# Kernel tuning notes

Measured on AMD Instinct MI355X. Metric: run time of the kernel, lower is better.

The kernel has to match this reference:

```python
"""One-layer hybrid decoder trunk: parallel sliding-window GQA (with sinks) and HGRN2 branches, merged by per-channel sigmoid gates.

Inputs:
  x          (BATCH, SEQ, D_MODEL) float32 residual stream
  positions  (BATCH, SEQ) int32 token positions (rotary)
  per-layer parameters stacked on a leading DEPTH axis, plus a trunk-level
  HGRN2 lower-bound table (DEPTH + 1, HGRN_FORGET_WIDTH) and a final norm gain.
Output:
  (BATCH, SEQ, D_MODEL) final-RMSNorm'd residual stream.
"""
import jax, jax.numpy as jnp
from jax import lax
import numpy as np

D_MODEL = 2048
BATCH = 2
SEQ = 16384
DEPTH = 1

ATTN_HEADS = 16
ATTN_KV_HEADS = 4
ATTN_HEAD_DIM = 64
ATTN_GROUP = ATTN_HEADS // ATTN_KV_HEADS
ATTN_WIDTH = ATTN_HEADS * ATTN_HEAD_DIM
KV_WIDTH = ATTN_KV_HEADS * ATTN_HEAD_DIM
WINDOW = 128
ATTN_BLOCK = 128
ROPE_THETA = 10000.0

HGRN_WIDTH = D_MODEL // 2
HGRN_EXPAND = 128
HGRN_HEADS = HGRN_WIDTH // HGRN_EXPAND
HGRN_KEY_DIM = HGRN_EXPAND
HGRN_VALUE_DIM = HGRN_WIDTH // HGRN_HEADS
HGRN_FORGET_WIDTH = HGRN_HEADS * HGRN_KEY_DIM
HGRN_CHUNK = 64

NORM_EPS = 1e-6

IN_SPLITS = (
    ATTN_WIDTH,
    KV_WIDTH,
    KV_WIDTH,
    ATTN_WIDTH,
    HGRN_FORGET_WIDTH,
    HGRN_FORGET_WIDTH,
    HGRN_WIDTH,
    HGRN_WIDTH,
    D_MODEL,
    D_MODEL,
)
IN_WIDTH = int(sum(IN_SPLITS))
SPLIT_POINTS = tuple(int(s) for s in np.cumsum(IN_SPLITS)[:-1])


def rms_norm(x, gain):
    xf = x.astype(jnp.float32)
    y = xf * lax.rsqrt(jnp.mean(xf * xf, axis=-1, keepdims=True) + NORM_EPS)
    return (y * gain.astype(jnp.float32)).astype(x.dtype)


def rotary(x, positions):
    half = x.shape[-1] // 2
    inv_freq = ROPE_THETA ** (-jnp.arange(half, dtype=jnp.float32) / half)
    ang = positions.astype(jnp.float32)[..., None] * inv_freq
    cos = jnp.cos(ang)[:, :, None, :]
    sin = jnp.sin(ang)[:, :, None, :]
    xf = x.astype(jnp.float32)
    x1, x2 = xf[..., :half], xf[..., half:]
    return jnp.concatenate([x1 * cos - x2 * sin, x2 * cos + x1 * sin], axis=-1).astype(x.dtype)


def sliding_window_attention(q, k, v, sinks):
    B, T = q.shape[0], q.shape[1]
    nb = T // ATTN_BLOCK
    qb = q.reshape(B, nb, ATTN_BLOCK, ATTN_KV_HEADS, ATTN_GROUP, ATTN_HEAD_DIM)

    def with_prev(a):
        ab = a.reshape(B, nb, ATTN_BLOCK, ATTN_KV_HEADS, ATTN_HEAD_DIM)
        prev = jnp.pad(ab[:, :-1], ((0, 0), (1, 0), (0, 0), (0, 0), (0, 0)))
        return jnp.concatenate([prev, ab], axis=2)

    kb, vb = with_prev(k), with_prev(v)
    scores = jnp.einsum('bnqhgd,bnkhd->bnhgqk', qb, kb).astype(jnp.float32) * (ATTN_HEAD_DIM ** -0.5)
    q_pos = jnp.arange(ATTN_BLOCK)[:, None] + ATTN_BLOCK
    k_pos = jnp.arange(2 * ATTN_BLOCK)[None, :]
    rel = q_pos - k_pos
    band = (rel >= 0) & (rel < WINDOW)
    has_prev = (jnp.arange(nb) > 0)[:, None, None] | (k_pos >= ATTN_BLOCK)[None]
    mask = band[None] & has_prev
    scores = jnp.where(mask[None, :, None, None], scores, -jnp.inf)
    sink = jnp.broadcast_to(
        sinks.astype(jnp.float32).reshape(1, 1, ATTN_KV_HEADS, ATTN_GROUP, 1, 1),
        scores.shape[:-1] + (1,))
    probs = jax.nn.softmax(jnp.concatenate([scores, sink], axis=-1), axis=-1)[..., :-1]
    out = jnp.einsum('bnhgqk,bnkhd->bnqhgd', probs.astype(v.dtype), vb)
    return out.reshape(B, T, ATTN_WIDTH)


def hgrn2_chunked(q, k, v, log_f):
    B, T, H, dk = q.shape
    dv = v.shape[-1]
    nc = T // HGRN_CHUNK

    def to_chunks(a):
        return a.reshape(B, nc, HGRN_CHUNK, H, a.shape[-1]).transpose(1, 0, 2, 3, 4)

    qc, kc, vc = to_chunks(q), to_chunks(k), to_chunks(v)
    bc = jnp.cumsum(to_chunks(log_f), axis=2)
    causal = jnp.tril(jnp.ones((HGRN_CHUNK, HGRN_CHUNK), dtype=bool))[None, :, :, None, None]

    def step(S, inp):
        qt, kt, vt, bt = inp
        diff = bt[:, :, None] - bt[:, None, :]
        decay = jnp.exp(jnp.where(causal, diff, -jnp.inf))
        scores = jnp.einsum('bthd,bshd,btshd->bhts', qt, kt, decay)
        o_intra = jnp.einsum('bhts,bshv->bthv', scores, vt)
        o_inter = jnp.einsum('bthd,bhdv->bthv', qt * jnp.exp(bt), S)
        b_last = bt[:, -1]
        k_dec = kt * jnp.exp(b_last[:, None] - bt)
        S_new = jnp.exp(b_last)[..., None] * S + jnp.einsum('bshd,bshv->bhdv', k_dec, vt)
        return S_new, o_intra + o_inter

    S0 = jnp.zeros((B, H, dk, dv), dtype=jnp.float32)
    _, o = lax.scan(step, S0, (qc, kc, vc, bc))
    return o.transpose(1, 0, 2, 3, 4).reshape(B, T, H, dv)


def setup_inputs(seed: int = 0) -> dict:
    key = jax.random.key(seed)
    ks = jax.random.split(key, 11)
    f32 = jnp.float32
    x = jax.random.normal(ks[0], (BATCH, SEQ, D_MODEL), f32)
    positions = jnp.broadcast_to(jnp.arange(SEQ, dtype=jnp.int32), (BATCH, SEQ))
    norm_gain = 1.0 + 0.02 * jax.random.normal(ks[1], (DEPTH, D_MODEL), f32)
    w_in = jax.random.normal(ks[2], (DEPTH, D_MODEL, IN_WIDTH), f32) * D_MODEL ** -0.5
    attn_sinks = 0.5 * jax.random.normal(ks[3], (DEPTH, ATTN_HEADS), f32)
    hgrn_lower_bounds = 0.1 * jax.random.normal(ks[4], (DEPTH + 1, HGRN_FORGET_WIDTH), f32)
    hgrn_norm_gain = 1.0 + 0.02 * jax.random.normal(ks[5], (DEPTH, HGRN_HEADS, HGRN_VALUE_DIM), f32)
    w_attn_out = jax.random.normal(ks[6], (DEPTH, ATTN_WIDTH, D_MODEL), f32) * ATTN_WIDTH ** -0.5
    w_hgrn_out = jax.random.normal(ks[7], (DEPTH, HGRN_WIDTH, D_MODEL), f32) * HGRN_WIDTH ** -0.5
    w_o = jax.random.normal(ks[8], (DEPTH, D_MODEL, D_MODEL), f32) * D_MODEL ** -0.5
    final_norm_gain = 1.0 + 0.02 * jax.random.normal(ks[9], (D_MODEL,), f32)
    return {"x": x, "positions": positions, "norm_gain": norm_gain, "w_in": w_in,
            "attn_sinks": attn_sinks, "hgrn_lower_bounds": hgrn_lower_bounds,
            "hgrn_norm_gain": hgrn_norm_gain, "w_attn_out": w_attn_out,
            "w_hgrn_out": w_hgrn_out, "w_o": w_o, "final_norm_gain": final_norm_gain}


def reference(x, positions, norm_gain, w_in, attn_sinks, hgrn_lower_bounds, hgrn_norm_gain,
              w_attn_out, w_hgrn_out, w_o, final_norm_gain):
    B, T = x.shape[0], x.shape[1]
    lower_bounds = jnp.cumsum(jax.nn.softmax(hgrn_lower_bounds.astype(jnp.float32), axis=0), axis=0)
    for l in range(DEPTH):
        h = rms_norm(x, norm_gain[l])
        proj = h @ w_in[l]
        (aq, ak, av, a_gate, hq, hf, hi, h_gate, m_attn, m_hgrn) = jnp.split(proj, SPLIT_POINTS, axis=-1)

        aq = rotary(aq.reshape(B, T, ATTN_HEADS, ATTN_HEAD_DIM), positions)
        ak = rotary(ak.reshape(B, T, ATTN_KV_HEADS, ATTN_HEAD_DIM), positions)
        av = av.reshape(B, T, ATTN_KV_HEADS, ATTN_HEAD_DIM)
        attn = sliding_window_attention(aq, ak, av, attn_sinks[l])
        y_attn = (attn * jax.nn.silu(a_gate)) @ w_attn_out[l]

        lb = lower_bounds[l]
        hf32 = hf.astype(jnp.float32)
        forget = lb + (1.0 - lb) * jax.nn.sigmoid(hf32)
        log_f = jnp.log(forget)
        k_in = (1.0 - lb) * jax.nn.sigmoid(-hf32)
        q_r = jax.nn.silu(hq.astype(jnp.float32)) * (HGRN_KEY_DIM ** -0.5)
        heads_k = (B, T, HGRN_HEADS, HGRN_KEY_DIM)
        o = hgrn2_chunked(q_r.reshape(heads_k), k_in.reshape(heads_k),
                          hi.astype(jnp.float32).reshape(B, T, HGRN_HEADS, HGRN_VALUE_DIM),
                          log_f.reshape(heads_k))
        o = rms_norm(o, hgrn_norm_gain[l]).reshape(B, T, HGRN_WIDTH).astype(x.dtype)
        y_hgrn = (o * jax.nn.silu(h_gate)) @ w_hgrn_out[l]

        merged = jax.nn.sigmoid(m_attn) * y_attn + jax.nn.sigmoid(m_hgrn) * y_hgrn
        x = x + merged @ w_o[l]
    return rms_norm(x, final_norm_gain)
```

## Files before the change

kernel.hip:

```cpp
#include <hip/hip_runtime.h>
#include <hip/hip_cooperative_groups.h>
#include <cstdio>
namespace cg = cooperative_groups;

#define LAS __attribute__((address_space(3)))
typedef unsigned short bf16_t;
typedef short bf16x8 __attribute__((ext_vector_type(8)));
typedef float f32x4 __attribute__((ext_vector_type(4)));
typedef float f32x2 __attribute__((ext_vector_type(2)));
typedef unsigned u32x4 __attribute__((ext_vector_type(4)));
typedef unsigned u32x2 __attribute__((ext_vector_type(2)));

constexpr int NB = 2, NT = 16384, NTOK = NB * NT, DM = 2048, INW = 10752;
constexpr int OQ = 0, OKK = 1024, OV = 1280, OAG = 1536, OHQ = 2560, OHF = 3584, OHI = 4608, OHG = 5632, OMA = 6656, OMH = 8704;
constexpr int NCHUNK = NT / 64;
constexpr int NHU = NB * 8 * NCHUNK;
constexpr int NAU = NB * (NT / 128) * 4;

constexpr size_t WS_HA = 0;
constexpr size_t WS_WIN = WS_HA + (size_t)NTOK * DM * 2;
constexpr size_t WS_WAO = WS_WIN + (size_t)INW * DM * 2;
constexpr size_t WS_WHO = WS_WAO + (size_t)DM * 1024 * 2;
constexpr size_t WS_WO = WS_WHO + (size_t)DM * 1024 * 2;
constexpr size_t WS_PROJ = WS_WO + (size_t)DM * DM * 2;
constexpr size_t WS_ROPE = WS_PROJ + (size_t)NTOK * INW * 2;
constexpr size_t WS_AATT = WS_ROPE + (size_t)NTOK * 32 * 8;
constexpr size_t WS_AHGR = WS_AATT + (size_t)NTOK * 1024 * 2;
constexpr size_t WS_DTOT = WS_AHGR + (size_t)NTOK * 1024 * 2;
constexpr size_t WS_RSS = WS_DTOT + (size_t)NHU * 128 * 4;
constexpr size_t WS_END = WS_RSS + (size_t)NTOK * 32 * 4;

struct Params {
    const float* x; const int* pos; const float* norm_gain; const float* w_in; const float* sinks; const float* lbt;
    const float* hgain; const float* w_ao; const float* w_ho; const float* w_o; const float* fgain;
    float* out; unsigned char* ws;
};

__constant__ float c_inv_freq[32] = {
    1.0f, 0.749894261f, 0.562341332f, 0.421696514f, 0.316227764f, 0.237137377f, 0.177827939f, 0.133352131f, 0.100000001f, 0.0749894157f,
    0.0562341325f, 0.0421696529f, 0.0316227749f, 0.0237137377f, 0.0177827943f, 0.0133352149f, 0.00999999978f, 0.00749894185f,
    0.00562341325f, 0.00421696482f, 0.00316227763f, 0.00237137359f, 0.00177827943f, 0.00133352145f, 0.00100000005f, 0.000749894243f,
    0.000562341302f, 0.000421696517f, 0.000316227757f, 0.00023713737f, 0.00017782794f, 0.00013335215f};

__device__ __forceinline__ float bf2f(bf16_t b) { return __uint_as_float(((unsigned)b) << 16); }
__device__ __forceinline__ float bflo(unsigned w) { return __uint_as_float(w << 16); }
__device__ __forceinline__ float bfhi(unsigned w) { return __uint_as_float(w & 0xffff0000u); }
__device__ __forceinline__ unsigned cvt_pk_bf16(float lo, float hi) { unsigned r; asm volatile("v_cvt_pk_bf16_f32 %0, %1, %2" : "=v"(r) : "v"(lo), "v"(hi)); return r; }
__device__ __forceinline__ float fast_rcp(float x) { return __builtin_amdgcn_rcpf(x); }
__device__ __forceinline__ float sigmoidf_(float v) { return fast_rcp(1.0f + __expf(-v)); }
__device__ __forceinline__ float wave_sum(float v) {
#pragma unroll
    for (int o = 32; o > 0; o >>= 1) v += __shfl_xor(v, o);
    return v;
}
__device__ __forceinline__ bf16x8 mk8(unsigned a, unsigned b, unsigned c, unsigned d) { u32x4 w; w.x = a; w.y = b; w.z = c; w.w = d; return __builtin_bit_cast(bf16x8, w); }

namespace pg8 {
constexpr int BM = 256, BK = 64, HALF = 128, HTB = HALF * BK * 2, STAGE_BYTES = 8 * HTB, NXCD = 8, WGM = 8;
__host__ __device__ __forceinline__ int lds_byte(int r, int c) { const int st = (r >> 4) * 2 + (c >> 5), rr = r & 15, cc = c & 31, ob = rr * 64 + cc * 2; return st * 1024 + (ob ^ (((ob >> 9) & 1) << 5)); }
__host__ __device__ __forceinline__ void stage_rc(int b, int& R, int& C) { const int st = b / 1024, sb = b % 1024, swz = sb ^ (((sb >> 9) & 1) << 5); R = (st >> 1) * 16 + swz / 64; C = (st & 1) * 32 + (swz % 64) / 2; }
__host__ __device__ __forceinline__ int perm32(int rho) { const int n = rho >> 4, i = rho & 15; return 8 * (i >> 2) + 4 * n + (i & 3); }

struct Unit { int pm, pn, kind; };
struct Gemm { const bf16_t* A0; const bf16_t* B0; const bf16_t* A1; const bf16_t* B1; int M, N, K; };

struct StaticOrder {
    int nM, nN, nwg, G, c, dual, R, reps;
    __device__ void init(int M, int N, int G_, int c_, int dual_, int reps_ = 1) { nM = M / BM; nN = N / BM; nwg = nM * nN; G = G_; c = c_; dual = dual_; R = (nwg + G - 1) / G; reps = reps_; }
    __device__ bool next(int i, Unit& u) const {
        if (i >= reps * (R << dual)) return false;
        const int it = (i >> dual) % R;
        const long L = (long)it * G + c; if (L >= nwg) return false;
        int wgid = (int)L; { const int q = nwg / NXCD, r = nwg % NXCD, xcd = wgid % NXCD, off = wgid / NXCD; wgid = (xcd < r ? xcd * (q + 1) : r * (q + 1) + (xcd - r) * q) + off; }
        const int nig = WGM * nN, gid = wgid / nig, fm = gid * WGM, gsz = (nM - fm) < WGM ? (nM - fm) : WGM;
        u.pm = fm + ((wgid % nig) % gsz); u.pn = (wgid % nig) / gsz; u.kind = i & dual; return true;
    }
};

template <class Epi>
__device__ __forceinline__ void gemm_phase(LAS unsigned char* lds, const Gemm g, const StaticOrder& S, const Epi& E) {
    const int tid = threadIdx.x, wid = __builtin_amdgcn_readfirstlane(tid >> 6), lane = tid & 63, wr = wid >> 2, wc = wid & 3, fr = lane & 15, fq = lane >> 4;
    const int K = g.K, nt = K / BK;
    unsigned voffA[2], voffB[2];
#pragma unroll
    for (int i = 0; i < 2; ++i) { int R, C; stage_rc(tid * 16 + i * 8192, R, C); const int Rb = Epi::PERM ? ((R & ~31) + perm32(R & 31)) : R;
        voffA[i] = (unsigned)(R * K + C) * 2u; voffB[i] = (unsigned)(Rb * K + C) * 2u; }
    const size_t kstep = (size_t)(BK * 2);
    const size_t hstep = (size_t)HALF * K * 2;
    const size_t tstep = 2 * hstep;
    const unsigned ldsw = (unsigned)wid * 1024u;
    const int aoff = lds_byte(wr * 64 + fr, fq * 8), boff = lds_byte(wc * 32 + fr, fq * 8);
#define PG8_SA(b, h) (((b) * 2 + (h)) * HTB)
#define PG8_SB(b, h) ((4 + (b) * 2 + (h)) * HTB)
#define PG8_STAGE(bufoff, gbase, voff) do { _Pragma("unroll") for (int _i = 0; _i < 2; ++_i) \
        __builtin_amdgcn_global_load_lds((const unsigned*)((const char*)(gbase) + (voff)[_i]), (LAS unsigned*)(lds + (bufoff) + ldsw + _i * 8192), 16, 0, 0); } while (0)
#define PG8_LDA(dst, b, h) do { _Pragma("unroll") for (int m = 0; m < 4; ++m) _Pragma("unroll") for (int k = 0; k < 2; ++k) dst[m][k] = *(const LAS bf16x8*)(lds + PG8_SA(b, h) + aoff + m * 2048 + k * 1024); } while (0)
#define PG8_LDB(dst, b, h) do { _Pragma("unroll") for (int n = 0; n < 2; ++n) _Pragma("unroll") for (int k = 0; k < 2; ++k) dst[n][k] = *(const LAS bf16x8*)(lds + PG8_SB(b, h) + boff + n * 2048 + k * 1024); } while (0)
#define PG8_MMA(ai, bj, At, Bt) do { __builtin_amdgcn_s_setprio(1); _Pragma("unroll") for (int m = 0; m < 4; ++m) _Pragma("unroll") for (int n = 0; n < 2; ++n) _Pragma("unroll") for (int k = 0; k < 2; ++k) \
        acc[ai][bj][m][n] = __builtin_amdgcn_mfma_f32_16x16x32_bf16(Bt[n][k], At[m][k], acc[ai][bj][m][n], 0, 0, 0); __builtin_amdgcn_s_setprio(0); } while (0)
#define PG8_WAIT_V(n) asm volatile("s_waitcnt vmcnt(" #n ")" ::: "memory")
#define PG8_WAIT_L(n) asm volatile("s_waitcnt lgkmcnt(" #n ")" ::: "memory")
#define PG8_BAR __builtin_amdgcn_s_barrier()
#define PG8_SCHED __builtin_amdgcn_sched_barrier(0)
    Unit cur, nxt; int ui = 0;
    if (!S.next(0, cur)) return;
    f32x4 acc[2][2][4][2];
#pragma unroll
    for (int a = 0; a < 2; ++a)
#pragma unroll
        for (int b = 0; b < 2; ++b)
#pragma unroll
            for (int m = 0; m < 4; ++m)
#pragma unroll
                for (int n = 0; n < 2; ++n) acc[a][b][m][n] = (f32x4){0.f, 0.f, 0.f, 0.f};
    bf16x8 At[4][2], B0[2][2], B1[2][2];
    const char* cA = (const char*)(cur.kind ? g.A1 : g.A0) + (size_t)cur.pm * tstep; const char* cB = (const char*)(cur.kind ? g.B1 : g.B0) + (size_t)cur.pn * tstep;
    PG8_STAGE(PG8_SB(0, 0), cB, voffB); PG8_STAGE(PG8_SA(0, 0), cA, voffA); PG8_STAGE(PG8_SB(0, 1), cB + hstep, voffB); PG8_STAGE(PG8_SA(0, 1), cA + hstep, voffA);
    if (wr == 1) PG8_BAR;
    PG8_WAIT_V(4); PG8_BAR;
    PG8_STAGE(PG8_SB(1, 0), cB + kstep, voffB); PG8_STAGE(PG8_SA(1, 0), cA + kstep, voffA); PG8_STAGE(PG8_SB(1, 1), cB + hstep + kstep, voffB);
    PG8_WAIT_V(6); PG8_BAR;
    for (;;) {
        const bool has_next = S.next(ui + 1, nxt);
        const char* nA = has_next ? (const char*)(nxt.kind ? g.A1 : g.A0) + (size_t)nxt.pm * tstep : cA; const char* nB = has_next ? (const char*)(nxt.kind ? g.B1 : g.B0) + (size_t)nxt.pn * tstep : cB;
        for (int t = 0; t < nt; t += 2) {
            const bool last = (t == nt - 2);
            const char* a1 = cA + (size_t)(t + 1) * kstep;
            const char* a2 = last ? nA : cA + (size_t)(t + 2) * kstep; const char* b2 = last ? nB : cB + (size_t)(t + 2) * kstep;
            const char* a3 = a2 + kstep; const char* b3 = b2 + kstep;
            PG8_LDB(B0, 0, 0); PG8_SCHED; PG8_LDA(At, 0, 0); PG8_STAGE(PG8_SA(1, 1), a1 + hstep, voffA);
            PG8_WAIT_L(8); PG8_BAR; PG8_WAIT_L(0); PG8_MMA(0, 0, At, B0); PG8_BAR; PG8_SCHED;
            PG8_LDB(B1, 0, 1); PG8_STAGE(PG8_SB(0, 0), b2, voffB);
            PG8_BAR; PG8_WAIT_L(0); PG8_MMA(0, 1, At, B1); PG8_BAR;
            PG8_LDA(At, 0, 1); PG8_STAGE(PG8_SA(0, 0), a2, voffA);
            PG8_BAR; PG8_WAIT_L(0); PG8_MMA(1, 0, At, B0); PG8_BAR; PG8_SCHED;
            PG8_STAGE(PG8_SB(0, 1), b2 + hstep, voffB);
            PG8_WAIT_V(6); PG8_BAR; PG8_MMA(1, 1, At, B1); PG8_BAR;
            PG8_LDB(B0, 1, 0); PG8_SCHED; PG8_LDA(At, 1, 0); PG8_STAGE(PG8_SA(0, 1), a2 + hstep, voffA);
            PG8_WAIT_L(8); PG8_BAR; PG8_WAIT_L(0); PG8_MMA(0, 0, At, B0); PG8_BAR; PG8_SCHED;
            PG8_LDB(B1, 1, 1); PG8_STAGE(PG8_SB(1, 0), b3, voffB);
            PG8_BAR; PG8_WAIT_L(0); PG8_MMA(0, 1, At, B1); PG8_BAR;
            PG8_LDA(At, 1, 1); PG8_STAGE(PG8_SA(1, 0), a3, voffA);
            PG8_BAR; PG8_WAIT_L(0); PG8_MMA(1, 0, At, B0); PG8_BAR; PG8_SCHED;
            PG8_STAGE(PG8_SB(1, 1), b3 + hstep, voffB);
            PG8_WAIT_V(6); PG8_BAR; PG8_MMA(1, 1, At, B1); PG8_BAR;
        }
        const bool keep = E(acc, cur, wr, wc, fr, fq);
        if (!has_next) break;
        if (!keep) {
#pragma unroll
            for (int a = 0; a < 2; ++a)
#pragma unroll
                for (int b = 0; b < 2; ++b)
#pragma unroll
                    for (int m = 0; m < 4; ++m)
#pragma unroll
                        for (int n = 0; n < 2; ++n) acc[a][b][m][n] = (f32x4){0.f, 0.f, 0.f, 0.f};
        }
        cur = nxt; cA = nA; cB = nB; ++ui;
    }
    PG8_WAIT_V(0);
    if (wr == 0) PG8_BAR;
    PG8_BAR;
#undef PG8_SA
#undef PG8_SB
#undef PG8_STAGE
#undef PG8_LDA
#undef PG8_LDB
#undef PG8_MMA
#undef PG8_WAIT_V
#undef PG8_WAIT_L
#undef PG8_BAR
#undef PG8_SCHED
}
}

struct EpiProj {
    static constexpr bool PERM = true;
    bf16_t* O;
    __device__ __forceinline__ bool operator()(f32x4 (&acc)[2][2][4][2], const pg8::Unit& u, int wr, int wc, int fr, int fq) const {
        const int pn = u.pn;
        int mode = 0; float scale = 1.0f;
        if ((pn >= 6 && pn < 10) || (pn >= 22 && pn < 26)) mode = 1;
        else if (pn >= 10 && pn < 14) { mode = 1; scale = 0.08838834764831845f; }
        else if (pn >= 26) mode = 2;
        const int row0 = u.pm * 256 + wr * 64 + fr, col0 = pn * 256 + wc * 32 + 8 * fq;
#pragma unroll
        for (int ai = 0; ai < 2; ++ai)
#pragma unroll
            for (int m = 0; m < 4; ++m) { bf16_t* rowp = O + (size_t)(row0 + ai * 128 + m * 16) * INW + col0;
#pragma unroll
                for (int bj = 0; bj < 2; ++bj) { f32x4 v0 = acc[ai][bj][m][0], v1 = acc[ai][bj][m][1];
                    if (mode != 0) {
#pragma unroll
                        for (int j = 0; j < 4; ++j) { const float s0 = sigmoidf_(v0[j]), s1 = sigmoidf_(v1[j]);
                            v0[j] = (mode == 1) ? v0[j] * s0 * scale : s0; v1[j] = (mode == 1) ? v1[j] * s1 * scale : s1; }
                    }
                    u32x4 w; w.x = cvt_pk_bf16(v0[0], v0[1]); w.y = cvt_pk_bf16(v0[2], v0[3]); w.z = cvt_pk_bf16(v1[0], v1[1]); w.w = cvt_pk_bf16(v1[2], v1[3]);
                    *(u32x4*)(rowp + bj * 128) = w; } }
        return false;
    }
};
struct EpiMerge {
    static constexpr bool PERM = true;
    const bf16_t* proj; bf16_t* O;
    __device__ __forceinline__ bool operator()(f32x4 (&acc)[2][2][4][2], const pg8::Unit& u, int wr, int wc, int fr, int fq) const {
        const int row0 = u.pm * 256 + wr * 64 + fr, col0 = u.pn * 256 + wc * 32 + 8 * fq;
#pragma unroll
        for (int ai = 0; ai < 2; ++ai)
#pragma unroll
            for (int m = 0; m < 4; ++m) { const size_t r = (size_t)(row0 + ai * 128 + m * 16);
#pragma unroll
                for (int bj = 0; bj < 2; ++bj) { const int c = col0 + bj * 128;
                    const u32x4 g2 = *(const u32x4*)(proj + r * INW + OMH + c);
                    float s2[8] = {bflo(g2.x), bfhi(g2.x), bflo(g2.y), bfhi(g2.y), bflo(g2.z), bfhi(g2.z), bflo(g2.w), bfhi(g2.w)};
                    if (u.kind == 0) {
                        const u32x4 g1 = *(const u32x4*)(proj + r * INW + OMA + c);
                        float s1[8] = {bflo(g1.x), bfhi(g1.x), bflo(g1.y), bfhi(g1.y), bflo(g1.z), bfhi(g1.z), bflo(g1.w), bfhi(g1.w)};
#pragma unroll
                        for (int j = 0; j < 4; ++j) { acc[ai][bj][m][0][j] *= s1[j] * fast_rcp(fmaxf(s2[j], 1e-20f)); acc[ai][bj][m][1][j] *= s1[4 + j] * fast_rcp(fmaxf(s2[4 + j], 1e-20f)); }
                    } else {
                        const f32x4 v0 = acc[ai][bj][m][0], v1 = acc[ai][bj][m][1];
                        u32x4 w; w.x = cvt_pk_bf16(v0[0] * s2[0], v0[1] * s2[1]); w.y = cvt_pk_bf16(v0[2] * s2[2], v0[3] * s2[3]);
                        w.z = cvt_pk_bf16(v1[0] * s2[4], v1[1] * s2[5]); w.w = cvt_pk_bf16(v1[2] * s2[6], v1[3] * s2[7]);
                        *(u32x4*)(O + r * DM + c) = w;
                    } } }
        return u.kind == 0;
    }
};
struct EpiResid {
    static constexpr bool PERM = true;
    const float* X; bf16_t* O; float* rss;
    __device__ __forceinline__ bool operator()(f32x4 (&acc)[2][2][4][2], const pg8::Unit& u, int wr, int wc, int fr, int fq) const {
        const int row0 = u.pm * 256 + wr * 64 + fr, col0 = u.pn * 256 + wc * 32 + 8 * fq;
#pragma unroll
        for (int ai = 0; ai < 2; ++ai)
#pragma unroll
            for (int m = 0; m < 4; ++m) { const size_t r = (size_t)(row0 + ai * 128 + m * 16); float ss = 0.f;
#pragma unroll
                for (int bj = 0; bj < 2; ++bj) { const size_t o = r * DM + col0 + bj * 128;
                    const f32x4 v0 = *(const f32x4*)(X + o) + acc[ai][bj][m][0], v1 = *(const f32x4*)(X + o + 4) + acc[ai][bj][m][1];
                    ss += v0[0] * v0[0] + v0[1] * v0[1] + v0[2] * v0[2] + v0[3] * v0[3] + v1[0] * v1[0] + v1[1] * v1[1] + v1[2] * v1[2] + v1[3] * v1[3];
                    u32x4 w; w.x = cvt_pk_bf16(v0[0], v0[1]); w.y = cvt_pk_bf16(v0[2], v0[3]); w.z = cvt_pk_bf16(v1[0], v1[1]); w.w = cvt_pk_bf16(v1[2], v1[3]);
                    *(u32x4*)(O + o) = w; }
                ss += __shfl_xor(ss, 16); ss += __shfl_xor(ss, 32);
                if (fq == 0) rss[r * 32 + u.pn * 4 + wc] = ss; }
        return false;
    }
};

__device__ __forceinline__ void transpose_tile_wave(const float* __restrict__ W, int K, int N, bf16_t* __restrict__ WT, int tile, int lane) {
    const int ntn = N >> 6; const int k0 = (tile / ntn) * 64, n0 = (tile % ntn) * 64;
    const float* src = W + (size_t)k0 * N + n0 + lane;
    float v[64];
#pragma unroll
    for (int i = 0; i < 64; ++i) v[i] = src[(size_t)i * N];
    bf16_t* dst = WT + (size_t)(n0 + lane) * K + k0;
#pragma unroll
    for (int i = 0; i < 8; ++i) { u32x4 w; w.x = cvt_pk_bf16(v[8 * i], v[8 * i + 1]); w.y = cvt_pk_bf16(v[8 * i + 2], v[8 * i + 3]); w.z = cvt_pk_bf16(v[8 * i + 4], v[8 * i + 5]); w.w = cvt_pk_bf16(v[8 * i + 6], v[8 * i + 7]);
        *(u32x4*)(dst + 8 * i) = w; }
}

__device__ __forceinline__ void phase_prep(const Params& p, unsigned char* shm) {
    const int tid = threadIdx.x, wid = tid >> 6, lane = tid & 63;
    bf16_t* hA = (bf16_t*)(p.ws + WS_HA);
    for (int r = blockIdx.x * 8 + wid; r < NTOK; r += gridDim.x * 8) {
        const f32x4* xr = (const f32x4*)(p.x + (size_t)r * DM);
        f32x4 v[8]; float ss = 0.f;
#pragma unroll
        for (int i = 0; i < 8; ++i) { v[i] = xr[lane + 64 * i]; ss += v[i][0] * v[i][0] + v[i][1] * v[i][1] + v[i][2] * v[i][2] + v[i][3] * v[i][3]; }
        ss = wave_sum(ss);
        const float rstd = rsqrtf(ss * (1.0f / DM) + 1e-6f);
#pragma unroll
        for (int i = 0; i < 8; ++i) { const f32x4 g = ((const f32x4*)p.norm_gain)[lane + 64 * i];
            u32x2 w; w.x = cvt_pk_bf16(v[i][0] * rstd * g[0], v[i][1] * rstd * g[1]); w.y = cvt_pk_bf16(v[i][2] * rstd * g[2], v[i][3] * rstd * g[3]);
            *(u32x2*)(hA + (size_t)r * DM + (lane + 64 * i) * 4) = w; }
    }
    constexpr int T_IN = (DM / 64) * (INW / 64), T_AO = (1024 / 64) * (DM / 64), T_WO = (DM / 64) * (DM / 64);
    for (int t = blockIdx.x * 8 + wid; t < T_IN + 2 * T_AO + T_WO; t += gridDim.x * 8) {
        if (t < T_IN) transpose_tile_wave(p.w_in, DM, INW, (bf16_t*)(p.ws + WS_WIN), t, lane);
        else if (t < T_IN + T_AO) transpose_tile_wave(p.w_ao, 1024, DM, (bf16_t*)(p.ws + WS_WAO), t - T_IN, lane);
        else if (t < T_IN + 2 * T_AO) transpose_tile_wave(p.w_ho, 1024, DM, (bf16_t*)(p.ws + WS_WHO), t - T_IN - T_AO, lane);
        else transpose_tile_wave(p.w_o, DM, DM, (bf16_t*)(p.ws + WS_WO), t - T_IN - 2 * T_AO, lane);
    }
    f32x2* rope = (f32x2*)(p.ws + WS_ROPE);
    for (int idx = blockIdx.x * 512 + tid; idx < NTOK * 32; idx += gridDim.x * 512) {
        const int tok = idx >> 5, i = idx & 31;
        const float ang = (float)p.pos[tok] * c_inv_freq[i];
        const double a = (double)ang; const double kq = rint(a * 0.63661977236758134308);
        const double r = fma(-kq, 1.5707963267948966192, a) - kq * 6.123233995736766e-17;
        const double r2 = r * r;
        double sn = r2 * (-1.0 / 39916800.0) + (1.0 / 362880.0); sn = sn * r2 - (1.0 / 5040.0); sn = sn * r2 + (1.0 / 120.0); sn = sn * r2 - (1.0 / 6.0); sn = sn * r2 * r + r;
        double cs = r2 * (1.0 / 479001600.0) - (1.0 / 3628800.0); cs = cs * r2 + (1.0 / 40320.0); cs = cs * r2 - (1.0 / 720.0); cs = cs * r2 + (1.0 / 24.0); cs = cs * r2 - 0.5; cs = cs * r2 + 1.0;
        const int q = ((int)(long long)kq) & 3;
        const double c_ = (q == 0) ? cs : (q == 1) ? -sn : (q == 2) ? -cs : sn;
        const double s_ = (q == 0) ? sn : (q == 1) ? cs : (q == 2) ? -sn : -cs;
        f32x2 o; o.x = (float)c_; o.y = (float)s_; rope[idx] = o;
    }
}

constexpr int KS_STRIDE = 72;
constexpr int VT_STRIDE = 264;
__device__ __forceinline__ void attn_unit(const Params& p, unsigned char* shm, int unit) {
    const bf16_t* proj = (const bf16_t*)(p.ws + WS_PROJ);
    const f32x2* rope = (const f32x2*)(p.ws + WS_ROPE);
    bf16_t* Aatt = (bf16_t*)(p.ws + WS_AATT);
    bf16_t* Ks = (bf16_t*)shm;
    bf16_t* Vt = (bf16_t*)(shm + 256 * KS_STRIDE * 2);
    const int tid = threadIdx.x, wid = tid >> 6, lane = tid & 63, fr = lane & 15, fq = lane >> 4;
    const int kvh = unit & 3, blk = unit >> 2, n = blk & 127, b = blk >> 7;
    const int tq0 = b * NT + n * 128;
    const int tk0 = tq0 - 128;
    {
        const int key = tid & 255, hc = tid >> 8; const bool valid = (n > 0) || (key >= 128);
        u32x4 o1a = {0, 0, 0, 0}, o1b = {0, 0, 0, 0}, o2a = {0, 0, 0, 0}, o2b = {0, 0, 0, 0};
        if (valid) {
            const size_t tok = (size_t)(tk0 + key);
            const bf16_t* kp = proj + tok * INW + OKK + kvh * 64 + hc * 16;
            const u32x4 x1a = *(const u32x4*)kp, x1b = *(const u32x4*)(kp + 8), x2a = *(const u32x4*)(kp + 32), x2b = *(const u32x4*)(kp + 40);
            const f32x4* rp = (const f32x4*)(rope + tok * 32 + hc * 16);
            unsigned x1[8] = {x1a.x, x1a.y, x1a.z, x1a.w, x1b.x, x1b.y, x1b.z, x1b.w};
            unsigned x2[8] = {x2a.x, x2a.y, x2a.z, x2a.w, x2b.x, x2b.y, x2b.z, x2b.w};
            unsigned r1[8], r2[8];
#pragma unroll
            for (int i = 0; i < 8; ++i) { const f32x4 cs = rp[i];
                const float a0 = bflo(x1[i]), a1 = bfhi(x1[i]), b0 = bflo(x2[i]), b1 = bfhi(x2[i]);
                r1[i] = cvt_pk_bf16(a0 * cs[0] - b0 * cs[1], a1 * cs[2] - b1 * cs[3]);
                r2[i] = cvt_pk_bf16(b0 * cs[0] + a0 * cs[1], b1 * cs[2] + a1 * cs[3]); }
            o1a = (u32x4){r1[0], r1[1], r1[2], r1[3]}; o1b = (u32x4){r1[4], r1[5], r1[6], r1[7]};
            o2a = (u32x4){r2[0], r2[1], r2[2], r2[3]}; o2b = (u32x4){r2[4], r2[5], r2[6], r2[7]};
        }
        bf16_t* kd = Ks + key * KS_STRIDE + hc * 16;
        *(u32x4*)kd = o1a; *(u32x4*)(kd + 8) = o1b; *(u32x4*)(kd + 32) = o2a; *(u32x4*)(kd + 40) = o2b;
    }
    {
        const int kp = tid & 127, dc = tid >> 7; const bool valid = (n > 0) || (kp >= 64);
        u32x4 va0 = {0, 0, 0, 0}, va1 = {0, 0, 0, 0}, vb0 = {0, 0, 0, 0}, vb1 = {0, 0, 0, 0};
        if (valid) {
            const bf16_t* vp = proj + (size_t)(tk0 + 2 * kp) * INW + OV + kvh * 64 + dc * 16;
            va0 = *(const u32x4*)vp; va1 = *(const u32x4*)(vp + 8); vb0 = *(const u32x4*)(vp + INW); vb1 = *(const u32x4*)(vp + INW + 8);
        }
        const unsigned a[8] = {va0.x, va0.y, va0.z, va0.w, va1.x, va1.y, va1.z, va1.w};
        const unsigned c[8] = {vb0.x, vb0.y, vb0.z, vb0.w, vb1.x, vb1.y, vb1.z, vb1.w};
        unsigned* vd = (unsigned*)(Vt + (dc * 16) * VT_STRIDE + 2 * kp);
#pragma unroll
        for (int i = 0; i < 8; ++i) {
            vd[(2 * i) * (VT_STRIDE / 2)] = (a[i] & 0xffffu) | (c[i] << 16);
            vd[(2 * i + 1) * (VT_STRIDE / 2)] = (a[i] >> 16) | (c[i] & 0xffff0000u);
        }
    }
    __syncthreads();
    const int g = wid >> 1, hq = kvh * 4 + g;
    const float sink = p.sinks[hq];
    for (int qi = 0; qi < 4; ++qi) {
        const int qt = (wid & 1) * 4 + qi, iq = qt * 16 + fr; const size_t tq = (size_t)(tq0 + iq);
        bf16x8 qf0, qf1;
        {
            const bf16_t* qp = proj + tq * INW + OQ + hq * 64 + fq * 8;
            const u32x4 x1 = *(const u32x4*)qp, x2 = *(const u32x4*)(qp + 32);
            const f32x4* rp = (const f32x4*)(rope + tq * 32 + fq * 8);
            const unsigned a[4] = {x1.x, x1.y, x1.z, x1.w}, c[4] = {x2.x, x2.y, x2.z, x2.w}; unsigned r1[4], r2[4];
#pragma unroll
            for (int i = 0; i < 4; ++i) { const f32x4 cs = rp[i];
                const float a0 = bflo(a[i]) * 0.125f, a1 = bfhi(a[i]) * 0.125f, b0 = bflo(c[i]) * 0.125f, b1 = bfhi(c[i]) * 0.125f;
                r1[i] = cvt_pk_bf16(a0 * cs[0] - b0 * cs[1], a1 * cs[2] - b1 * cs[3]);
                r2[i] = cvt_pk_bf16(b0 * cs[0] + a0 * cs[1], b1 * cs[2] + a1 * cs[3]); }
            qf0 = mk8(r1[0], r1[1], r1[2], r1[3]); qf1 = mk8(r2[0], r2[1], r2[2], r2[3]);
        }
        f32x4 s[9];
#pragma unroll
        for (int k9 = 0; k9 < 9; ++k9) {
            const bf16_t* kr = Ks + ((qt + k9) * 16 + fr) * KS_STRIDE + fq * 8;
            const bf16x8 a0 = *(const bf16x8*)kr, a1 = *(const bf16x8*)(kr + 32);
            f32x4 z = {0.f, 0.f, 0.f, 0.f};
            z = __builtin_amdgcn_mfma_f32_16x16x32_bf16(a0, qf0, z, 0, 0, 0);
            s[k9] = __builtin_amdgcn_mfma_f32_16x16x32_bf16(a1, qf1, z, 0, 0, 0);
        }
        float mx = sink;
#pragma unroll
        for (int k9 = 0; k9 < 9; ++k9)
#pragma unroll
            for (int j = 0; j < 4; ++j) { const int jw = (qt + k9) * 16 + fq * 4 + j;
                const bool vis = (jw > iq) && (jw <= iq + 128) && (n > 0 || jw >= 128);
                s[k9][j] = vis ? s[k9][j] : -INFINITY; mx = fmaxf(mx, s[k9][j]); }
        mx = fmaxf(mx, __shfl_xor(mx, 16)); mx = fmaxf(mx, __shfl_xor(mx, 32));
        float l = 0.f;
#pragma unroll
        for (int k9 = 0; k9 < 9; ++k9)
#pragma unroll
            for (int j = 0; j < 4; ++j) { const float e = __expf(s[k9][j] - mx); s[k9][j] = e; l += e; }
        l += __shfl_xor(l, 16); l += __shfl_xor(l, 32);
        l += __expf(sink - mx);
        const float inv_l = 1.0f / l;
        bf16x8 pf[5];
#pragma unroll
        for (int pp = 0; pp < 4; ++pp) pf[pp] = mk8(cvt_pk_bf16(s[2 * pp][0], s[2 * pp][1]), cvt_pk_bf16(s[2 * pp][2], s[2 * pp][3]), cvt_pk_bf16(s[2 * pp + 1][0], s[2 * pp + 1][1]), cvt_pk_bf16(s[2 * pp + 1][2], s[2 * pp + 1][3]));
        pf[4] = mk8(cvt_pk_bf16(s[8][0], s[8][1]), cvt_pk_bf16(s[8][2], s[8][3]), 0u, 0u);
        f32x4 o[4];
#pragma unroll
// ... 68 lines not shown
#pragma unroll
        for (int s2 = 0; s2 < 4; ++s2) { const float v = segsum[s2 * 128 + d]; btot += v; if (s2 < seg) off += v; }
        { unsigned w[8];
#pragma unroll
          for (int i = 0; i < 8; ++i) { const float k0 = kk[2 * i] * __expf(btot - (off + bp[2 * i])), k1 = kk[2 * i + 1] * __expf(btot - (off + bp[2 * i + 1])); w[i] = cvt_pk_bf16(k0, k1); }
          bf16_t* kd = KdT + d * H_STRIDE64 + seg * 16; *(u32x4*)kd = (u32x4){w[0], w[1], w[2], w[3]}; *(u32x4*)(kd + 8) = (u32x4){w[4], w[5], w[6], w[7]}; }
        if (seg == 0) dsh[d] = __expf(btot);
        bsum += btot;
        __syncthreads();
        const f32x4 dv = *(const f32x4*)(dsh + 16 * wid + fq * 4);
#pragma unroll
        for (int vt = 0; vt < 8; ++vt) acc[vt] *= dv;
#pragma unroll
        for (int ks = 0; ks < 2; ++ks) { const bf16x8 a = *(const bf16x8*)(KdT + (16 * wid + fr) * H_STRIDE64 + ks * 32 + fq * 8);
#pragma unroll
            for (int vt = 0; vt < 8; ++vt) { const bf16x8 bv = *(const bf16x8*)(Vt + (16 * vt + fr) * H_STRIDE64 + ks * 32 + fq * 8);
                acc[vt] = __builtin_amdgcn_mfma_f32_16x16x32_bf16(a, bv, acc[vt], 0, 0, 0); } }
        __syncthreads();
    }
#pragma unroll
    for (int vt = 0; vt < 8; ++vt) *(f32x4*)(UT + (size_t)(16 * vt + fr) * 128 + 16 * wid + fq * 4) = acc[vt];
    if (seg == 0) dtot[d] = __expf(bsum);
}

__device__ __forceinline__ void hgrn_scan(const Params& p) {
    const float* dtot = (const float*)(p.ws + WS_DTOT);
    for (int gidx = blockIdx.x * 512 + threadIdx.x; gidx < 16 * 8192; gidx += gridDim.x * 512) {
        const int sq = gidx >> 13, e = (gidx & 8191) * 2, d = e & 127;
        float* base = p.out + (size_t)sq * NSC * 16384 + e; const float* db = dtot + (size_t)sq * NSC * 128 + d;
        f32x2 S = {0.f, 0.f};
        for (int c0 = 0; c0 < NSC; c0 += 8) {
            f32x2 U[8], D[8];
#pragma unroll
            for (int i = 0; i < 8; ++i) { U[i] = *(const f32x2*)(base + (size_t)(c0 + i) * 16384); D[i] = *(const f32x2*)(db + (size_t)(c0 + i) * 128); }
#pragma unroll
            for (int i = 0; i < 8; ++i) { *(f32x2*)(base + (size_t)(c0 + i) * 16384) = S; S = D[i] * S + U[i]; }
        }
    }
}

__device__ __forceinline__ void hgrn_out_unit(const Params& p, unsigned char* shm, int u) {
    const bf16_t* proj = (const bf16_t*)(p.ws + WS_PROJ);
    const float* ST = p.out + (size_t)u * 16384;
    bf16_t* Ahg = (bf16_t*)(p.ws + WS_AHGR);
    bf16_t* Qs = (bf16_t*)shm;
    bf16_t* Ks2 = (bf16_t*)(shm + 17408);
    bf16_t* Vt = (bf16_t*)(shm + 34816);
    bf16_t* KdT = (bf16_t*)(shm + 53248);
    bf16_t* St = (bf16_t*)(shm + 71680);
    float* segsum = (float*)(shm + 106496);
    float* eref = segsum + 512;
    float* dsh = eref + 128;
    float* part = dsh + 128;
    const int tid = threadIdx.x, wid = tid >> 6, lane = tid & 63, fr = lane & 15, fq = lane >> 4;
    const int sc = u & 63, sq = u >> 6, h = sq & 7, b = sq >> 3; const size_t r0 = (size_t)b * NT + (size_t)sc * 256;
    const int d = tid & 127, seg = tid >> 7;
    const int tt = wid & 3, vh = wid >> 2;
    const float lb = fast_rcp(1.0f + __expf(p.lbt[1024 + h * 128 + d] - p.lbt[h * 128 + d]));
    f32x4 acc[8];
#pragma unroll
    for (int vt = 0; vt < 8; ++vt) acc[vt] = *(const f32x4*)(ST + (size_t)(16 * vt + fr) * 128 + 16 * wid + fq * 4);
    f32x4 gn[4];
#pragma unroll
    for (int vt = 0; vt < 4; ++vt) gn[vt] = *(const f32x4*)(p.hgain + h * 128 + 16 * (vh * 4 + vt) + fq * 4);
    HgrnRaw R; hgrn_load_raw(proj, r0, h, d, seg, R);
    unsigned hq[16];
#pragma unroll
    for (int i = 0; i < 16; ++i) hq[i] = proj[(r0 + seg * 16 + i) * INW + OHQ + h * 128 + d];
#pragma unroll 1
    for (int cc = 0; cc < 4; ++cc) {
        const size_t rc = r0 + (size_t)cc * 64;
        float bp[16], kk[16];
        hgrn_gates(R, lb, bp, kk);
        segsum[seg * 128 + d] = bp[15];
        hgrn_store_vt(R, Vt, d, seg);
        __syncthreads();
        float off = 0.f, btot = 0.f;
#pragma unroll
        for (int s2 = 0; s2 < 4; ++s2) { const float v = segsum[s2 * 128 + d]; btot += v; if (s2 < seg) off += v; }
        const float bref = segsum[d] + segsum[128 + d];
        if (seg == 0) { eref[d] = __expf(bref); dsh[d] = __expf(btot); }
        { unsigned w[8];
#pragma unroll
          for (int i = 0; i < 8; ++i) { const float k0 = kk[2 * i] * __expf(btot - (off + bp[2 * i])), k1 = kk[2 * i + 1] * __expf(btot - (off + bp[2 * i + 1])); w[i] = cvt_pk_bf16(k0, k1); }
          bf16_t* kd = KdT + d * H_STRIDE64 + seg * 16; *(u32x4*)kd = (u32x4){w[0], w[1], w[2], w[3]}; *(u32x4*)(kd + 8) = (u32x4){w[4], w[5], w[6], w[7]}; }
#pragma unroll
        for (int i = 0; i < 16; ++i) { const float bb = off + bp[i] - bref; const int t = seg * 16 + i;
            const float qv = __uint_as_float(hq[i] << 16);
            const unsigned qk = cvt_pk_bf16(qv * __expf(bb), kk[i] * __expf(-bb));
            Qs[t * H_STRIDE128 + d] = (bf16_t)(qk & 0xffffu); Ks2[t * H_STRIDE128 + d] = (bf16_t)(qk >> 16); }
        if (cc < 3) { hgrn_load_raw(proj, rc + 64, h, d, seg, R);
#pragma unroll
            for (int i = 0; i < 16; ++i) hq[i] = proj[(rc + 64 + seg * 16 + i) * INW + OHQ + h * 128 + d]; }
        const size_t r = rc + 16 * tt + fr;
        u32x2 gt[4];
#pragma unroll
        for (int vt = 0; vt < 4; ++vt) gt[vt] = *(const u32x2*)(proj + r * INW + OHG + h * 128 + 16 * (vh * 4 + vt) + fq * 4);
        __syncthreads();
        { const f32x4 er = *(const f32x4*)(eref + 16 * wid + fq * 4);
#pragma unroll
          for (int vt = 0; vt < 8; ++vt) { const f32x4 sv = acc[vt] * er; u32x2 w; w.x = cvt_pk_bf16(sv[0], sv[1]); w.y = cvt_pk_bf16(sv[2], sv[3]);
              *(u32x2*)(St + (16 * vt + fr) * H_STRIDE128 + 16 * wid + fq * 4) = w; } }
        __syncthreads();
        bf16x8 bq[4];
#pragma unroll
        for (int ks = 0; ks < 4; ++ks) bq[ks] = *(const bf16x8*)(Qs + (16 * tt + fr) * H_STRIDE128 + ks * 32 + fq * 8);
        f32x4 pa[4];
#pragma unroll
        for (int st = 0; st < 4; ++st) { pa[st] = (f32x4){0.f, 0.f, 0.f, 0.f};
            if (st <= tt) {
#pragma unroll
                for (int ks = 0; ks < 4; ++ks) { const bf16x8 a = *(const bf16x8*)(Ks2 + (16 * st + fr) * H_STRIDE128 + ks * 32 + fq * 8);
                    pa[st] = __builtin_amdgcn_mfma_f32_16x16x32_bf16(a, bq[ks], pa[st], 0, 0, 0); }
#pragma unroll
                for (int j = 0; j < 4; ++j) { const int s_ = 16 * st + fq * 4 + j, t_ = 16 * tt + fr; pa[st][j] = (s_ <= t_) ? pa[st][j] : 0.f; }
            } }
        bf16x8 pf[2];
#pragma unroll
        for (int pp = 0; pp < 2; ++pp) pf[pp] = mk8(cvt_pk_bf16(pa[2 * pp][0], pa[2 * pp][1]), cvt_pk_bf16(pa[2 * pp][2], pa[2 * pp][3]), cvt_pk_bf16(pa[2 * pp + 1][0], pa[2 * pp + 1][1]), cvt_pk_bf16(pa[2 * pp + 1][2], pa[2 * pp + 1][3]));
        f32x4 o[4]; float ss = 0.f;
#pragma unroll
        for (int vt = 0; vt < 4; ++vt) { const int vrow = 16 * (vh * 4 + vt) + fr; o[vt] = (f32x4){0.f, 0.f, 0.f, 0.f};
#pragma unroll
            for (int pp = 0; pp < 2; ++pp) { const u32x2 lo = *(const u32x2*)(Vt + vrow * H_STRIDE64 + (2 * pp) * 16 + fq * 4), hi = *(const u32x2*)(Vt + vrow * H_STRIDE64 + (2 * pp + 1) * 16 + fq * 4);
                o[vt] = __builtin_amdgcn_mfma_f32_16x16x32_bf16(mk8(lo.x, lo.y, hi.x, hi.y), pf[pp], o[vt], 0, 0, 0); }
#pragma unroll
            for (int ks = 0; ks < 4; ++ks) { const bf16x8 a = *(const bf16x8*)(St + vrow * H_STRIDE128 + ks * 32 + fq * 8);
                o[vt] = __builtin_amdgcn_mfma_f32_16x16x32_bf16(a, bq[ks], o[vt], 0, 0, 0); }
            ss += o[vt][0] * o[vt][0] + o[vt][1] * o[vt][1] + o[vt][2] * o[vt][2] + o[vt][3] * o[vt][3]; }
        ss += __shfl_xor(ss, 16); ss += __shfl_xor(ss, 32);
        if (fq == 0) part[vh * 64 + 16 * tt + fr] = ss;
        if (cc < 3) {
            const f32x4 dv = *(const f32x4*)(dsh + 16 * wid + fq * 4);
#pragma unroll
            for (int vt = 0; vt < 8; ++vt) acc[vt] *= dv;
#pragma unroll
            for (int ks = 0; ks < 2; ++ks) { const bf16x8 a = *(const bf16x8*)(KdT + (16 * wid + fr) * H_STRIDE64 + ks * 32 + fq * 8);
#pragma unroll
                for (int vt = 0; vt < 8; ++vt) { const bf16x8 bv = *(const bf16x8*)(Vt + (16 * vt + fr) * H_STRIDE64 + ks * 32 + fq * 8);
                    acc[vt] = __builtin_amdgcn_mfma_f32_16x16x32_bf16(a, bv, acc[vt], 0, 0, 0); } }
        }
        __syncthreads();
        const float tot = part[16 * tt + fr] + part[64 + 16 * tt + fr];
        const float rstd = rsqrtf(tot * (1.0f / 128.0f) + 1e-6f);
#pragma unroll
        for (int vt = 0; vt < 4; ++vt) { const int col = h * 128 + 16 * (vh * 4 + vt) + fq * 4;
            u32x2 w; w.x = cvt_pk_bf16(o[vt][0] * rstd * gn[vt][0] * bflo(gt[vt].x), o[vt][1] * rstd * gn[vt][1] * bfhi(gt[vt].x)); w.y = cvt_pk_bf16(o[vt][2] * rstd * gn[vt][2] * bflo(gt[vt].y), o[vt][3] * rstd * gn[vt][3] * bfhi(gt[vt].y));
            *(u32x2*)(Ahg + r * 1024 + col) = w; }
    }
}

__device__ __forceinline__ void phase_final(const Params& p) {
    const int tid = threadIdx.x, wid = tid >> 6, lane = tid & 63;
    const float* rss = (const float*)(p.ws + WS_RSS);
    const bf16_t* xn = (const bf16_t*)(p.ws + WS_AATT);
    for (int r = blockIdx.x * 8 + wid; r < NTOK; r += gridDim.x * 8) {
        u32x4 xv[4];
#pragma unroll
        for (int i = 0; i < 4; ++i) xv[i] = *(const u32x4*)(xn + (size_t)r * DM + (lane + 64 * i) * 8);
        float ss = (lane < 32) ? rss[(size_t)r * 32 + lane] : 0.f;
        ss = wave_sum(ss);
        const float rstd = rsqrtf(ss * (1.0f / DM) + 1e-6f);
        float* orow = p.out + (size_t)r * DM;
#pragma unroll
        for (int i = 0; i < 4; ++i) { const int c0 = (lane + 64 * i) * 8;
            const f32x4 g0 = *(const f32x4*)(p.fgain + c0), g1 = *(const f32x4*)(p.fgain + c0 + 4);
            f32x4 a, b; a[0] = bflo(xv[i].x) * rstd * g0[0]; a[1] = bfhi(xv[i].x) * rstd * g0[1]; a[2] = bflo(xv[i].y) * rstd * g0[2]; a[3] = bfhi(xv[i].y) * rstd * g0[3];
            b[0] = bflo(xv[i].z) * rstd * g1[0]; b[1] = bfhi(xv[i].z) * rstd * g1[1]; b[2] = bflo(xv[i].w) * rstd * g1[2]; b[3] = bfhi(xv[i].w) * rstd * g1[3];
            *(f32x4*)(orow + c0) = a; *(f32x4*)(orow + c0 + 4) = b; }
    }
}

#define REP1 1
#define REP2 1
#define REP4 1
#define REP5 1
#define REP6 1
__global__ void __launch_bounds__(512, 2) fwd_megakernel(Params p) {
    extern __shared__ __attribute__((aligned(16))) unsigned char shm[];
    cg::grid_group grid = cg::this_grid();
    const int G = (int)gridDim.x, c = (int)blockIdx.x;
    phase_prep(p, shm);
    grid.sync();
    { pg8::Gemm g; g.A0 = (const bf16_t*)(p.ws + WS_HA); g.B0 = (const bf16_t*)(p.ws + WS_WIN); g.A1 = g.A0; g.B1 = g.B0; g.M = NTOK; g.N = INW; g.K = DM;
      pg8::StaticOrder S; S.init(NTOK, INW, G, c, 0, REP1); EpiProj E; E.O = (bf16_t*)(p.ws + WS_PROJ);
      pg8::gemm_phase<EpiProj>((LAS unsigned char*)shm, g, S, E); }
    grid.sync();
    for (int rep = 0; rep < REP2; ++rep) {
    for (int u = c; u < NAU; u += G) attn_unit(p, shm, u);
    for (int u = c; u < NSU; u += G) hgrn_local_unit(p, shm, u); }
    grid.sync();
    hgrn_scan(p);
    grid.sync();
    for (int rep = 0; rep < REP4; ++rep) for (int u = c; u < NSU; u += G) hgrn_out_unit(p, shm, u);
    grid.sync();
    { pg8::Gemm g; g.A0 = (const bf16_t*)(p.ws + WS_AATT); g.B0 = (const bf16_t*)(p.ws + WS_WAO); g.A1 = (const bf16_t*)(p.ws + WS_AHGR); g.B1 = (const bf16_t*)(p.ws + WS_WHO); g.M = NTOK; g.N = DM; g.K = 1024;
      pg8::StaticOrder S; S.init(NTOK, DM, G, c, 1, REP5); EpiMerge E; E.proj = (const bf16_t*)(p.ws + WS_PROJ); E.O = (bf16_t*)(p.ws + WS_HA);
      pg8::gemm_phase<EpiMerge>((LAS unsigned char*)shm, g, S, E); }
    grid.sync();
    { pg8::Gemm g; g.A0 = (const bf16_t*)(p.ws + WS_HA); g.B0 = (const bf16_t*)(p.ws + WS_WO); g.A1 = g.A0; g.B1 = g.B0; g.M = NTOK; g.N = DM; g.K = DM;
      pg8::StaticOrder S; S.init(NTOK, DM, G, c, 0, REP6); EpiResid E; E.X = p.x; E.O = (bf16_t*)(p.ws + WS_AATT); E.rss = (float*)(p.ws + WS_RSS);
      pg8::gemm_phase<EpiResid>((LAS unsigned char*)shm, g, S, E); }
    grid.sync();
    phase_final(p);
}

extern "C" void kernel_launch(void* const* d_in, const int* in_sizes, int n_in, void* d_out, int out_size, void* d_ws, size_t ws_size, hipStream_t stream) {
    constexpr size_t kDynLds = pg8::STAGE_BYTES;
    static int grid_blocks = 0;
    if (grid_blocks == 0) {
        if (ws_size < WS_END) { fprintf(stderr, "kernel_launch: workspace too small: %zu < %zu\n", ws_size, (size_t)WS_END); grid_blocks = -1; return; }
        int dev = 0, cus = 0, per_cu = 0;
        (void)hipGetDevice(&dev);
        (void)hipDeviceGetAttribute(&cus, hipDeviceAttributeMultiprocessorCount, dev);
        if (hipFuncSetAttribute((const void*)fwd_megakernel, hipFuncAttributeMaxDynamicSharedMemorySize, (int)kDynLds) != hipSuccess) { fprintf(stderr, "kernel_launch: hipFuncSetAttribute failed\n"); grid_blocks = -1; return; }
        if (hipOccupancyMaxActiveBlocksPerMultiprocessor(&per_cu, (const void*)fwd_megakernel, 512, kDynLds) != hipSuccess || per_cu < 1) { fprintf(stderr, "kernel_launch: occupancy query failed (%d)\n", per_cu); (void)hipGetLastError(); grid_blocks = -1; return; }
        if (per_cu > 1) per_cu = 1;
        grid_blocks = cus * per_cu;
    }
    if (grid_blocks < 0) return;
    Params p{};
    p.x = (const float*)d_in[0]; p.pos = (const int*)d_in[1]; p.norm_gain = (const float*)d_in[2]; p.w_in = (const float*)d_in[3]; p.sinks = (const float*)d_in[4];
    p.lbt = (const float*)d_in[5]; p.hgain = (const float*)d_in[6]; p.w_ao = (const float*)d_in[7]; p.w_ho = (const float*)d_in[8]; p.w_o = (const float*)d_in[9];
    p.fgain = (const float*)d_in[10]; p.out = (float*)d_out; p.ws = (unsigned char*)d_ws;
    void* args[] = {&p};
    hipError_t e = hipLaunchCooperativeKernel((const void*)fwd_megakernel, dim3(grid_blocks), dim3(512), args, kDynLds, stream);
    if (e != hipSuccess) fprintf(stderr, "cooperative launch failed: %s (grid %d)\n", hipGetErrorString(e), grid_blocks);
}
```

Baseline: 2.669 ms.

## Move residual add and RMS partial sums from out-projection epilogue into final norm

The final GEMM epilogue now writes only the bf16 projection result, with no fp32 residual load and no per-row partial sum of squares. The final phase reloads x and y, adds them, computes the row RMS itself and writes the normalized output. Non-temporal stores and loads are used in several epilogues and in the final phase. A disabled probe flag and a rep field in the work unit are also added. Numerics change slightly because the residual sum is no longer rounded to bf16 before normalization, though y itself is still rounded to bf16.

```diff
diff --git a/kernel.hip b/kernel.hip
--- a/kernel.hip
+++ b/kernel.hip
@@ -61,7 +61,7 @@
 __host__ __device__ __forceinline__ void stage_rc(int b, int& R, int& C) { const int st = b / 1024, sb = b % 1024, swz = sb ^ (((sb >> 9) & 1) << 5); R = (st >> 1) * 16 + swz / 64; C = (st & 1) * 32 + (swz % 64) / 2; }
 __host__ __device__ __forceinline__ int perm32(int rho) { const int n = rho >> 4, i = rho & 15; return 8 * (i >> 2) + 4 * n + (i & 3); }
 
-struct Unit { int pm, pn, kind; };
+struct Unit { int pm, pn, kind, rep; };
 struct Gemm { const bf16_t* A0; const bf16_t* B0; const bf16_t* A1; const bf16_t* B1; int M, N, K; };
 
 struct StaticOrder {
@@ -73,7 +73,7 @@
         const long L = (long)it * G + c; if (L >= nwg) return false;
         int wgid = (int)L; { const int q = nwg / NXCD, r = nwg % NXCD, xcd = wgid % NXCD, off = wgid / NXCD; wgid = (xcd < r ? xcd * (q + 1) : r * (q + 1) + (xcd - r) * q) + off; }
         const int nig = WGM * nN, gid = wgid / nig, fm = gid * WGM, gsz = (nM - fm) < WGM ? (nM - fm) : WGM;
-        u.pm = fm + ((wgid % nig) % gsz); u.pn = (wgid % nig) / gsz; u.kind = i & dual; return true;
+        u.pm = fm + ((wgid % nig) % gsz); u.pn = (wgid % nig) / gsz; u.kind = i & dual; u.rep = (i >> dual) / R; return true;
     }
 };
 
@@ -175,10 +175,12 @@
 }
 }
 
+#define PROBE_SKIP_EPI 0
 struct EpiProj {
     static constexpr bool PERM = true;
     bf16_t* O;
     __device__ __forceinline__ bool operator()(f32x4 (&acc)[2][2][4][2], const pg8::Unit& u, int wr, int wc, int fr, int fq) const {
+        if (PROBE_SKIP_EPI && u.rep) return false;
         const int pn = u.pn;
         int mode = 0; float scale = 1.0f;
         if ((pn >= 6 && pn < 10) || (pn >= 22 && pn < 26)) mode = 1;
@@ -197,7 +199,7 @@
                             v0[j] = (mode == 1) ? v0[j] * s0 * scale : s0; v1[j] = (mode == 1) ? v1[j] * s1 * scale : s1; }
                     }
                     u32x4 w; w.x = cvt_pk_bf16(v0[0], v0[1]); w.y = cvt_pk_bf16(v0[2], v0[3]); w.z = cvt_pk_bf16(v1[0], v1[1]); w.w = cvt_pk_bf16(v1[2], v1[3]);
-                    *(u32x4*)(rowp + bj * 128) = w; } }
+                    __builtin_nontemporal_store(w, (u32x4*)(rowp + bj * 128)); } }
         return false;
     }
 };
@@ -228,23 +230,19 @@
         return u.kind == 0;
     }
 };
-struct EpiResid {
+struct EpiY {
     static constexpr bool PERM = true;
-    const float* X; bf16_t* O; float* rss;
+    bf16_t* O;
     __device__ __forceinline__ bool operator()(f32x4 (&acc)[2][2][4][2], const pg8::Unit& u, int wr, int wc, int fr, int fq) const {
         const int row0 = u.pm * 256 + wr * 64 + fr, col0 = u.pn * 256 + wc * 32 + 8 * fq;
 #pragma unroll
         for (int ai = 0; ai < 2; ++ai)
 #pragma unroll
-            for (int m = 0; m < 4; ++m) { const size_t r = (size_t)(row0 + ai * 128 + m * 16); float ss = 0.f;
-#pragma unroll
-                for (int bj = 0; bj < 2; ++bj) { const size_t o = r * DM + col0 + bj * 128;
-                    const f32x4 v0 = *(const f32x4*)(X + o) + acc[ai][bj][m][0], v1 = *(const f32x4*)(X + o + 4) + acc[ai][bj][m][1];
-                    ss += v0[0] * v0[0] + v0[1] * v0[1] + v0[2] * v0[2] + v0[3] * v0[3] + v1[0] * v1[0] + v1[1] * v1[1] + v1[2] * v1[2] + v1[3] * v1[3];
+            for (int m = 0; m < 4; ++m) { bf16_t* rowp = O + (size_t)(row0 + ai * 128 + m * 16) * DM + col0;
+#pragma unroll
+                for (int bj = 0; bj < 2; ++bj) { const f32x4 v0 = acc[ai][bj][m][0], v1 = acc[ai][bj][m][1];
                     u32x4 w; w.x = cvt_pk_bf16(v0[0], v0[1]); w.y = cvt_pk_bf16(v0[2], v0[3]); w.z = cvt_pk_bf16(v1[0], v1[1]); w.w = cvt_pk_bf16(v1[2], v1[3]);
-                    *(u32x4*)(O + o) = w; }
-                ss += __shfl_xor(ss, 16); ss += __shfl_xor(ss, 32);
-                if (fq == 0) rss[r * 32 + u.pn * 4 + wc] = ss; }
+                    __builtin_nontemporal_store(w, (u32x4*)(rowp + bj * 128)); } }
         return false;
     }
 };
@@ -619,22 +617,28 @@
 
 __device__ __forceinline__ void phase_final(const Params& p) {
     const int tid = threadIdx.x, wid = tid >> 6, lane = tid & 63;
-    const float* rss = (const float*)(p.ws + WS_RSS);
-    const bf16_t* xn = (const bf16_t*)(p.ws + WS_AATT);
+    const bf16_t* yb = (const bf16_t*)(p.ws + WS_AATT);
     for (int r = blockIdx.x * 8 + wid; r < NTOK; r += gridDim.x * 8) {
-        u32x4 xv[4];
-#pragma unroll
-        for (int i = 0; i < 4; ++i) xv[i] = *(const u32x4*)(xn + (size_t)r * DM + (lane + 64 * i) * 8);
-        float ss = (lane < 32) ? rss[(size_t)r * 32 + lane] : 0.f;
+        const float* xr = p.x + (size_t)r * DM;
+        f32x4 v[8]; float ss = 0.f;
+#pragma unroll
+        for (int i = 0; i < 4; ++i) { const int c0 = (lane + 64 * i) * 8;
+            const u32x4 yv = __builtin_nontemporal_load((const u32x4*)(yb + (size_t)r * DM + c0));
+            const f32x4 x0 = __builtin_nontemporal_load((const f32x4*)(xr + c0)), x1 = __builtin_nontemporal_load((const f32x4*)(xr + c0 + 4));
+            f32x4 a, b; a[0] = x0[0] + bflo(yv.x); a[1] = x0[1] + bfhi(yv.x); a[2] = x0[2] + bflo(yv.y); a[3] = x0[3] + bfhi(yv.y);
+            b[0] = x1[0] + bflo(yv.z); b[1] = x1[1] + bfhi(yv.z); b[2] = x1[2] + bflo(yv.w); b[3] = x1[3] + bfhi(yv.w);
+            ss += a[0] * a[0] + a[1] * a[1] + a[2] * a[2] + a[3] * a[3] + b[0] * b[0] + b[1] * b[1] + b[2] * b[2] + b[3] * b[3];
+            v[2 * i] = a; v[2 * i + 1] = b; }
         ss = wave_sum(ss);
         const float rstd = rsqrtf(ss * (1.0f / DM) + 1e-6f);
         float* orow = p.out + (size_t)r * DM;
 #pragma unroll
         for (int i = 0; i < 4; ++i) { const int c0 = (lane + 64 * i) * 8;
             const f32x4 g0 = *(const f32x4*)(p.fgain + c0), g1 = *(const f32x4*)(p.fgain + c0 + 4);
-            f32x4 a, b; a[0] = bflo(xv[i].x) * rstd * g0[0]; a[1] = bfhi(xv[i].x) * rstd * g0[1]; a[2] = bflo(xv[i].y) * rstd * g0[2]; a[3] = bfhi(xv[i].y) * rstd * g0[3];
-            b[0] = bflo(xv[i].z) * rstd * g1[0]; b[1] = bfhi(xv[i].z) * rstd * g1[1]; b[2] = bflo(xv[i].w) * rstd * g1[2]; b[3] = bfhi(xv[i].w) * rstd * g1[3];
-            *(f32x4*)(orow + c0) = a; *(f32x4*)(orow + c0 + 4) = b; }
+            f32x4 a = v[2 * i], b = v[2 * i + 1];
+            a[0] = a[0] * rstd * g0[0]; a[1] = a[1] * rstd * g0[1]; a[2] = a[2] * rstd * g0[2]; a[3] = a[3] * rstd * g0[3];
+            b[0] = b[0] * rstd * g1[0]; b[1] = b[1] * rstd * g1[1]; b[2] = b[2] * rstd * g1[2]; b[3] = b[3] * rstd * g1[3];
+            __builtin_nontemporal_store(a, (f32x4*)(orow + c0)); __builtin_nontemporal_store(b, (f32x4*)(orow + c0 + 4)); }
     }
 }
 
@@ -666,8 +670,8 @@
       pg8::gemm_phase<EpiMerge>((LAS unsigned char*)shm, g, S, E); }
     grid.sync();
     { pg8::Gemm g; g.A0 = (const bf16_t*)(p.ws + WS_HA); g.B0 = (const bf16_t*)(p.ws + WS_WO); g.A1 = g.A0; g.B1 = g.B0; g.M = NTOK; g.N = DM; g.K = DM;
-      pg8::StaticOrder S; S.init(NTOK, DM, G, c, 0, REP6); EpiResid E; E.X = p.x; E.O = (bf16_t*)(p.ws + WS_AATT); E.rss = (float*)(p.ws + WS_RSS);
-      pg8::gemm_phase<EpiResid>((LAS unsigned char*)shm, g, S, E); }
+      pg8::StaticOrder S; S.init(NTOK, DM, G, c, 0, REP6); EpiY E; E.O = (bf16_t*)(p.ws + WS_AATT);
+      pg8::gemm_phase<EpiY>((LAS unsigned char*)shm, g, S, E); }
     grid.sync();
     phase_final(p);
 }
```

Result: no change. 2.619 ms (-1.9%).
